# Optimization experiments

Hardware: AMD Instinct MI355X
Metric: run time of the kernel (lower is better)

## Reference

```python
import math
import jax, jax.numpy as jnp
from jax import lax

D_MODEL = 1024
BATCH = 16
SEQ = 2048
DEPTH = 4

HEAD_DIM = 64
N_HEADS_MIX = D_MODEL // HEAD_DIM
N_FOX = N_HEADS_MIX // 2
N_MOBA = N_HEADS_MIX - N_FOX
FOX_W = N_FOX * HEAD_DIM
MOBA_W = N_MOBA * HEAD_DIM
IN_COLS = 3 * FOX_W + N_FOX + 3 * MOBA_W
FOX_Q_BLOCK = 128
MOBA_BLOCK = 256
MOBA_TOPK = 3
MOBA_Q_CHUNK = 16
N_BUCKETS = 32
MAX_DISTANCE = 128
N_MEM = 256
N_CROSS_HEADS = 4
CROSS_HEAD_DIM = D_MODEL // N_CROSS_HEADS
N_EXPERTS = 32
TOP_K = 4
D_EXPERT = D_MODEL
SWIGLU_LIMIT = 7.0
SWIGLU_ALPHA = 1.702
EXPERT_BLOCK = 128
DEEPNORM_ALPHA = (2 * DEPTH) ** 0.25
DEEPNORM_BETA = (8 * DEPTH) ** -0.25
LN_EPS = 1e-5


def layer_norm(x, g, b):
    x32 = x.astype(jnp.float32)
    mu = jnp.mean(x32, axis=-1, keepdims=True)
    var = jnp.mean(jnp.square(x32 - mu), axis=-1, keepdims=True)
    y = (x32 - mu) * lax.rsqrt(var + LN_EPS)
    return (y * g.astype(jnp.float32) + b.astype(jnp.float32)).astype(x.dtype)


def split_heads(t, n_heads, head_dim):
    B, S, _ = t.shape
    return t.reshape(B, S, n_heads, head_dim).transpose(0, 2, 1, 3)


def merge_heads(t):
    B, H, S, d = t.shape
    return t.transpose(0, 2, 1, 3).reshape(B, S, H * d)


def t5_bucket(dist):
    max_exact = N_BUCKETS // 2
    n = jnp.maximum(dist, 0)
    nf = jnp.maximum(n, 1).astype(jnp.float32)
    large = max_exact + (jnp.log(nf / max_exact) / math.log(MAX_DISTANCE / max_exact)
                         * (N_BUCKETS - max_exact)).astype(jnp.int32)
    large = jnp.minimum(large, N_BUCKETS - 1)
    return jnp.where(n < max_exact, n, large)


def fox_attention(q, k, v, log_f):
    B, H, S, d = q.shape
    c = jnp.cumsum(log_f, axis=-1)
    scale = d ** -0.5
    kpos = jnp.arange(S)

    def block(i):
        start = i * FOX_Q_BLOCK
        qb = lax.dynamic_slice_in_dim(q, start, FOX_Q_BLOCK, axis=2)
        cb = lax.dynamic_slice_in_dim(c, start, FOX_Q_BLOCK, axis=2)
        qpos = start + jnp.arange(FOX_Q_BLOCK)
        logits = jnp.einsum('bhqd,bhkd->bhqk', qb, k,
                            preferred_element_type=jnp.float32) * scale
        logits = logits + cb[..., :, None] - c[..., None, :]
        logits = jnp.where(kpos[None, :] <= qpos[:, None], logits, -jnp.inf)
        p = jax.nn.softmax(logits, axis=-1)
        return jnp.einsum('bhqk,bhkd->bhqd', p.astype(v.dtype), v)

    out = lax.map(block, jnp.arange(S // FOX_Q_BLOCK))
    return jnp.moveaxis(out, 0, 2).reshape(B, H, S, d)


def moba_attention(q, k, v, rel_bias):
    B, H, S, d = q.shape
    nblk = -(-S // MOBA_BLOCK)
    pad = nblk * MOBA_BLOCK - S
    kp = jnp.pad(k, ((0, 0), (0, 0), (0, pad), (0, 0)))
    vp = jnp.pad(v, ((0, 0), (0, 0), (0, pad), (0, 0)))
    kb = kp.reshape(B, H, nblk, MOBA_BLOCK, d)
    vb = vp.reshape(B, H, nblk, MOBA_BLOCK, d)
    kmean = jnp.mean(kb.astype(jnp.float32), axis=3)
    n_sel = min(MOBA_TOPK, nblk)
    scale = d ** -0.5
    bias_tab = rel_bias.T.astype(jnp.float32)
    bidx = jnp.arange(B)[:, None, None, None]
    hidx = jnp.arange(H)[None, :, None, None]
    hidx5 = jnp.arange(H)[None, :, None, None, None]
    offs = jnp.arange(MOBA_BLOCK)

    def chunk(ci):
        start = ci * MOBA_Q_CHUNK
        qc = lax.dynamic_slice_in_dim(q, start, MOBA_Q_CHUNK, axis=2)
        qpos = start + jnp.arange(MOBA_Q_CHUNK)
        own = start // MOBA_BLOCK
        gate = jnp.einsum('bhcd,bhnd->bhcn', qc.astype(jnp.float32), kmean)
        gate = jnp.where(jnp.arange(nblk) < own, gate, -jnp.inf)
        gval, sel = lax.top_k(gate, n_sel)
        sel_ok = gval > -jnp.inf
        ks = kb[bidx, hidx, sel]
        vs = vb[bidx, hidx, sel]
        lg_sel = jnp.einsum('bhcd,bhcnkd->bhcnk', qc, ks,
                            preferred_element_type=jnp.float32) * scale
        dist_sel = qpos[None, None, :, None, None] - (sel[..., None] * MOBA_BLOCK + offs)
        lg_sel = lg_sel + bias_tab[hidx5, t5_bucket(dist_sel)]
        lg_sel = jnp.where(sel_ok[..., None], lg_sel, -jnp.inf)
        k_own = lax.dynamic_slice_in_dim(kp, own * MOBA_BLOCK, MOBA_BLOCK, axis=2)
        v_own = lax.dynamic_slice_in_dim(vp, own * MOBA_BLOCK, MOBA_BLOCK, axis=2)
        lg_own = jnp.einsum('bhcd,bhkd->bhck', qc, k_own,
                            preferred_element_type=jnp.float32) * scale
        dist_own = qpos[:, None] - (own * MOBA_BLOCK + offs)[None, :]
        lg_own = lg_own + bias_tab[:, t5_bucket(dist_own)][None]
        lg_own = jnp.where(dist_own >= 0, lg_own, -jnp.inf)
        logits = jnp.concatenate(
            [lg_sel.reshape(B, H, MOBA_Q_CHUNK, n_sel * MOBA_BLOCK), lg_own], axis=-1)
        p = jax.nn.softmax(logits, axis=-1).astype(v.dtype)
        p_sel = p[..., :n_sel * MOBA_BLOCK].reshape(B, H, MOBA_Q_CHUNK, n_sel, MOBA_BLOCK)
        p_own = p[..., n_sel * MOBA_BLOCK:]
        return (jnp.einsum('bhcnk,bhcnkd->bhcd', p_sel, vs)
                + jnp.einsum('bhck,bhkd->bhcd', p_own, v_own))

    out = lax.map(chunk, jnp.arange(S // MOBA_Q_CHUNK))
    return jnp.moveaxis(out, 0, 2).reshape(B, H, S, d)


def hybrid_mixer(x, w_in, b_forget, w_out, rel_bias):
    proj = jnp.einsum('bsd,de->bse', x, w_in)
    cuts = [FOX_W, 2 * FOX_W, 3 * FOX_W, 3 * FOX_W + N_FOX,
            3 * FOX_W + N_FOX + MOBA_W, 3 * FOX_W + N_FOX + 2 * MOBA_W]
    q_f, k_f, v_f, f_logit, q_m, k_m, v_m = jnp.split(proj, cuts, axis=-1)
    log_f = jax.nn.log_sigmoid((f_logit + b_forget).astype(jnp.float32))
    log_f = log_f.transpose(0, 2, 1)
    o_f = fox_attention(split_heads(q_f, N_FOX, HEAD_DIM), split_heads(k_f, N_FOX, HEAD_DIM),
                        split_heads(v_f, N_FOX, HEAD_DIM), log_f)
    o_m = moba_attention(split_heads(q_m, N_MOBA, HEAD_DIM), split_heads(k_m, N_MOBA, HEAD_DIM),
                         split_heads(v_m, N_MOBA, HEAD_DIM), rel_bias)
    o = merge_heads(jnp.concatenate([o_f, o_m.astype(o_f.dtype)], axis=1))
    return jnp.einsum('bse,ed->bsd', o, w_out)


def memory_cross_attention(x, mem, w_q, w_k, w_v, w_o):
    q = split_heads(jnp.einsum('bsd,de->bse', x, w_q), N_CROSS_HEADS, CROSS_HEAD_DIM)
    k = split_heads(jnp.einsum('bmd,de->bme', mem, w_k), N_CROSS_HEADS, CROSS_HEAD_DIM)
    v = split_heads(jnp.einsum('bmd,de->bme', mem, w_v), N_CROSS_HEADS, CROSS_HEAD_DIM)
    logits = jnp.einsum('bhsd,bhmd->bhsm', q, k,
                        preferred_element_type=jnp.float32) * CROSS_HEAD_DIM ** -0.5
    p = jax.nn.softmax(logits, axis=-1).astype(v.dtype)
    o = merge_heads(jnp.einsum('bhsm,bhmd->bhsd', p, v))
    return jnp.einsum('bse,ed->bsd', o, w_o)


def moe_ffn(x, w_router, b_router, w_gate_up, b_gate_up, w_down, b_down):
    B, S, D = x.shape
    T = B * S
    TK = T * TOP_K
    xt = x.reshape(T, D)
    logits = (xt @ w_router + b_router).astype(jnp.float32)
    top_val, top_idx = lax.top_k(logits, TOP_K)
    gates = jax.nn.softmax(top_val, axis=-1)
    e_flat = top_idx.reshape(-1)
    order = jnp.argsort(e_flat)
    e_sorted = e_flat[order]
    counts = jnp.zeros((N_EXPERTS,), jnp.int32).at[e_flat].add(1)
    padded = ((counts + EXPERT_BLOCK - 1) // EXPERT_BLOCK) * EXPERT_BLOCK
    start = jnp.cumsum(counts) - counts
    pend = jnp.cumsum(padded)
    pstart = pend - padded
    rank = jnp.arange(TK, dtype=jnp.int32) - start[e_sorted]
    dest = jnp.zeros((TK,), jnp.int32).at[order].set(pstart[e_sorted] + rank)
    n_blocks = -(-TK // EXPERT_BLOCK) + N_EXPERTS
    n_pad = n_blocks * EXPERT_BLOCK
    slot_token = jnp.full((n_pad,), T, jnp.int32).at[dest].set(
        jnp.arange(TK, dtype=jnp.int32) // TOP_K)
    x_pad = jnp.concatenate([xt, jnp.zeros((1, D), xt.dtype)], axis=0)
    xs = x_pad[slot_token].reshape(n_blocks, EXPERT_BLOCK, D)
    block_expert = jnp.minimum(
        jnp.searchsorted(pend, jnp.arange(n_blocks, dtype=jnp.int32) * EXPERT_BLOCK, side='right'),
        N_EXPERTS - 1)

    def expert_block(args):
        xb, e = args
        h = xb @ w_gate_up[e] + b_gate_up[e]
        g, u = h[:, :D_EXPERT], h[:, D_EXPERT:]
        g = jnp.minimum(g, SWIGLU_LIMIT)
        u = jnp.clip(u, -SWIGLU_LIMIT, SWIGLU_LIMIT)
        glu = g * jax.nn.sigmoid(g * SWIGLU_ALPHA)
        return ((u + 1.0) * glu) @ w_down[e] + b_down[e]

    ys = lax.map(expert_block, (xs, block_expert)).reshape(n_pad, D)
    y = jnp.einsum('tkd,tk->td', ys[dest].reshape(T, TOP_K, D), gates.astype(ys.dtype))
    return y.reshape(B, S, D)


def setup_inputs(seed: int = 0) -> dict:
    key = jax.random.key(seed)
    ks = jax.random.split(key, 24)
    D, L, F, E = D_MODEL, DEPTH, D_EXPERT, N_EXPERTS
    beta = DEEPNORM_BETA

    def nrm(k, shape, scale):
        return jax.random.normal(k, shape, jnp.float32) * scale

    col_scale = jnp.concatenate([
        jnp.ones((2 * FOX_W,), jnp.float32), jnp.full((FOX_W,), beta, jnp.float32),
        jnp.ones((N_FOX + 2 * MOBA_W,), jnp.float32), jnp.full((MOBA_W,), beta, jnp.float32)])
    return {
        "x": nrm(ks[0], (BATCH, SEQ, D), 1.0),
        "mem": nrm(ks[1], (BATCH, N_MEM, D), 1.0),
        "w_in": nrm(ks[2], (L, D, IN_COLS), D ** -0.5) * col_scale,
        "b_forget": 3.0 + nrm(ks[3], (L, N_FOX), 1.0),
        "w_mix_out": nrm(ks[4], (L, D, D), beta * D ** -0.5),
        "rel_bias": nrm(ks[5], (N_BUCKETS, N_MOBA), 0.5),
        "ln1_g": 1.0 + nrm(ks[6], (L, D), 0.02),
        "ln1_b": nrm(ks[7], (L, D), 0.02),
        "w_cq": nrm(ks[8], (L, D, D), D ** -0.5),
        "w_ck": nrm(ks[9], (L, D, D), D ** -0.5),
        "w_cv": nrm(ks[10], (L, D, D), beta * D ** -0.5),
        "w_co": nrm(ks[11], (L, D, D), beta * D ** -0.5),
        "ln2_g": 1.0 + nrm(ks[12], (L, D), 0.02),
        "ln2_b": nrm(ks[13], (L, D), 0.02),
        "w_router": nrm(ks[14], (L, D, E), D ** -0.5),
        "b_router": nrm(ks[15], (L, E), 0.01),
        "w_gate_up": nrm(ks[16], (L, E, D, 2 * F), beta * D ** -0.5),
        "b_gate_up": nrm(ks[17], (L, E, 2 * F), 0.01),
        "w_down": nrm(ks[18], (L, E, F, D), beta * F ** -0.5),
        "b_down": nrm(ks[19], (L, E, D), 0.01),
        "ln3_g": 1.0 + nrm(ks[20], (L, D), 0.02),
        "ln3_b": nrm(ks[21], (L, D), 0.02),
    }


def reference(x, mem, w_in, b_forget, w_mix_out, rel_bias, ln1_g, ln1_b,
              w_cq, w_ck, w_cv, w_co, ln2_g, ln2_b,
              w_router, b_router, w_gate_up, b_gate_up, w_down, b_down,
              ln3_g, ln3_b):
    for l in range(DEPTH):
        h = hybrid_mixer(x, w_in[l], b_forget[l], w_mix_out[l], rel_bias)
        x = layer_norm(DEEPNORM_ALPHA * x + h, ln1_g[l], ln1_b[l])
        h = memory_cross_attention(x, mem, w_cq[l], w_ck[l], w_cv[l], w_co[l])
        x = layer_norm(DEEPNORM_ALPHA * x + h, ln2_g[l], ln2_b[l])
        h = moe_ffn(x, w_router[l], b_router[l], w_gate_up[l], b_gate_up[l],
                    w_down[l], b_down[l])
        x = layer_norm(DEEPNORM_ALPHA * x + h, ln3_g[l], ln3_b[l])
    return x
```

## Files before the change

kernel.hip:

```cpp
#include <hip/hip_runtime.h>
#include <cstdio>
#include <cstdint>
#include <cmath>

#define GAS __attribute__((address_space(1)))
#define LAS __attribute__((address_space(3)))
typedef unsigned short bf16_t;
typedef short bf16x8 __attribute__((ext_vector_type(8)));
typedef float f32x4 __attribute__((ext_vector_type(4)));
typedef float f32x2 __attribute__((ext_vector_type(2)));
typedef float f32x16 __attribute__((ext_vector_type(16)));
typedef unsigned u32x4 __attribute__((ext_vector_type(4)));
typedef unsigned u32x2 __attribute__((ext_vector_type(2)));
typedef short s16x4 __attribute__((ext_vector_type(4)));

constexpr int NB = 16, SEQ = 2048, DM = 1024, NL = 4, T = NB * SEQ;
constexpr int NMEM = 256, TM = NB * NMEM;
constexpr int NE = 32, TOPK = 4, TK = T * TOPK;
constexpr int IN_COLS = 3080, IN_N = 3072;
constexpr int FCOL = 1536;
constexpr float LN_EPS = 1e-5f;
constexpr float DN_ALPHA = 1.681792830507429f;
constexpr float LOG2E = 1.4426950408889634f;
constexpr float C2_ATT = 0.125f * LOG2E;
constexpr float C2_CROSS = 0.0625f * LOG2E;
constexpr int ECAP = 32768;
constexpr int MAXTILES = 544;

__device__ __forceinline__ unsigned cvt_pk_bf16(float lo, float hi) { unsigned r; asm volatile("v_cvt_pk_bf16_f32 %0, %1, %2" : "=v"(r) : "v"(lo), "v"(hi)); return r; }
__device__ __forceinline__ float bf2f(unsigned short b) { return __uint_as_float((unsigned)b << 16); }
#include <hip/hip_bf16.h>
typedef GAS unsigned gu32;
typedef GAS unsigned long long gu64;
#define RLX_AGENT __ATOMIC_RELAXED, __HIP_MEMORY_SCOPE_AGENT
namespace pg8 {
constexpr int BM = 256, BK = 64, HALF = 128, HTB = HALF * BK * 2  , STAGE_BYTES = 8 * HTB, NXCD = 8, WGM = 8;

__host__ __device__ __forceinline__ int lds_byte(int r, int c) { const int st = (r >> 4) * 2 + (c >> 5), rr = r & 15, cc = c & 31, ob = rr * 64 + cc * 2; return st * 1024 + (ob ^ (((ob >> 9) & 1) << 5)); }
__host__ __device__ __forceinline__ void stage_rc(int b, int& R, int& C) { const int st = b / 1024, sb = b % 1024, swz = sb ^ (((sb >> 9) & 1) << 5); R = (st >> 1) * 16 + swz / 64; C = (st & 1) * 32 + (swz % 64) / 2; }
__host__ __device__ __forceinline__ int perm32(int rho) { const int n = rho >> 4, i = rho & 15; return 8 * (i >> 2) + 4 * n + (i & 3); }

struct Unit { long abyte, bbyte; int orow, ocol, aux, grow, gcnt; };
struct Gemm { const bf16_t* A; const bf16_t* Bt; int lda, ldb, K; const int* gtok; };

__device__ __forceinline__ int xcd_chunk(int L, int nwg) { const int q = nwg / NXCD, r = nwg % NXCD, xcd = L % NXCD, off = L / NXCD; return (xcd < r ? xcd * (q + 1) : r * (q + 1) + (xcd - r) * q) + off; }

template <int MODE> struct GridOrder {
    int nM, nN, nwg, G, c, lda, ldb;
    __device__ __forceinline__ void init(int nM_, int nN_, int G_, int c_, int lda_, int ldb_) { nM = nM_; nN = nN_; nwg = nM * nN; G = G_; c = c_; lda = lda_; ldb = ldb_; }
    __device__ __forceinline__ bool next(int i, Unit& u) const {
        const long L = (long)i * G + c; if (L >= nwg) return false;
        const int wgid = xcd_chunk((int)L, nwg);
// ... 648 lines not shown
    GAS f32x4* o = (GAS f32x4*)p + lane;
#pragma unroll
    for (int j = 0; j < 4; ++j) o[64 * j] = v[j];
}
__device__ __forceinline__ void row_store_bf16(bf16_t* p, int lane, const f32x4 (&v)[4]) {
    GAS u32x2* o = (GAS u32x2*)p + lane;
#pragma unroll
    for (int j = 0; j < 4; ++j) { u32x2 w; w.x = cvt_pk_bf16(v[j][0], v[j][1]); w.y = cvt_pk_bf16(v[j][2], v[j][3]); o[64 * j] = w; }
}
__device__ __forceinline__ void row_layernorm(f32x4 (&v)[4], const f32x4 (&g)[4], const f32x4 (&b)[4]) {
    float s = 0.f;
#pragma unroll
    for (int j = 0; j < 4; ++j) s += (v[j][0] + v[j][1]) + (v[j][2] + v[j][3]);
    const float mean = wave_sum(s) * (1.f / DM); float s2 = 0.f;
#pragma unroll
    for (int j = 0; j < 4; ++j) { v[j] = v[j] - mean; s2 += (v[j][0] * v[j][0] + v[j][1] * v[j][1]) + (v[j][2] * v[j][2] + v[j][3] * v[j][3]); }
    const float rstd = 1.f / sqrtf(wave_sum(s2) * (1.f / DM) + LN_EPS);
#pragma unroll
    for (int j = 0; j < 4; ++j) v[j] = v[j] * rstd * g[j] + b[j];
}
template <int H, int MASK, int N> __device__ __forceinline__ void bfly_step(float (&v)[N], int lane) {
    const bool up = (lane & MASK) != 0;
#pragma unroll
    for (int i = 0; i < H; ++i) { const float a = v[i], b = v[i + H]; const float send = up ? a : b, keep = up ? b : a; v[i] = keep + __shfl_xor(send, MASK); }
}
__device__ __forceinline__ void butterfly64(float (&v)[64], int lane) { bfly_step<32, 32>(v, lane); bfly_step<16, 16>(v, lane); bfly_step<8, 8>(v, lane); bfly_step<4, 4>(v, lane); bfly_step<2, 2>(v, lane); bfly_step<1, 1>(v, lane); }
__device__ __forceinline__ void butterfly32(float (&v)[32], int lane) { bfly_step<16, 32>(v, lane); bfly_step<8, 16>(v, lane); bfly_step<4, 8>(v, lane); bfly_step<2, 4>(v, lane); bfly_step<1, 2>(v, lane); v[0] += __shfl_xor(v[0], 1); }
template <int E> __device__ __forceinline__ void thin_dot(const f32x4 (&xn)[4][4], const LAS float* w, int ws, int lane, float (&acc)[4 * E]) {
#pragma unroll
    for (int i = 0; i < 4 * E; ++i) acc[i] = 0.f;
#pragma unroll
    for (int e = 0; e < E; ++e)
#pragma unroll
        for (int j = 0; j < 4; ++j) { const f32x4 wv = *(const LAS f32x4*)(w + e * ws + 4 * lane + 256 * j);
#pragma unroll
            for (int r = 0; r < 4; ++r) { float a = acc[r * E + e]; a = fmaf(xn[r][j][0], wv[0], a); a = fmaf(xn[r][j][1], wv[1], a); a = fmaf(xn[r][j][2], wv[2], a); a = fmaf(xn[r][j][3], wv[3], a); acc[r * E + e] = a; } }
}
__device__ __forceinline__ float log_sigmoid(float z) { const float a = fabsf(z); return fminf(z, 0.f) - log1pf(__expf(-a)); }

__device__ __forceinline__ void forget_rows(const f32x4 (&xn)[4][4], const LAS float* wf, const float* bf, float* logf, int t0, int lane) {
    float acc[32]; thin_dot<8>(xn, wf, 1024, lane, acc); butterfly32(acc, lane);
    const int r = lane >> 4, h = (lane >> 1) & 7, t = t0 + r;
    if ((lane & 1) == 0) logf[(size_t)((t >> 11) * 8 + h) * SEQ + (t & (SEQ - 1))] = log_sigmoid(acc[0] + bf[h]);
}
__device__ __forceinline__ void load_wf(const float* w_in_l, LAS float* wf, int tid) {
    for (int idx = tid; idx < 8192; idx += NWAVES * 64) { const int k = idx >> 3, h = idx & 7; wf[h * 1024 + k] = w_in_l[(size_t)k * IN_COLS + FCOL + h]; }
}

template <int MAPK> __device__ __forceinline__ int wt_map(int n) {
    if (MAPK == 0) return n;
    if (MAPK == 1) return n < FCOL ? n : (n < FCOL + 8 ? -1 : n - 8);
    return ((n & 1023) >> 7) * 256 + (n >> 10) * 128 + (n & 127);
}
template <int MAPK> __device__ __forceinline__ void transpose_item(const float* W, int K, int N, bf16_t* WT, LAS float* scr, int item, int lane) {
    const int nblk = (N + 31) / 32, kb = item / nblk, nb = item % nblk, k0 = 64 * kb, n0 = 32 * nb;
    const int nn = n0 + (lane & 31);
#pragma unroll 8
    for (int i = 0; i < 32; ++i) { const int kk = 2 * i + (lane >> 5); scr[kk * 33 + (lane & 31)] = (nn < N) ? W[(size_t)(k0 + kk) * N + nn] : 0.f; }
    LDS_WAIT(); asm volatile("" ::: "memory");
    const int c = lane & 7;
#pragma unroll
    for (int j = 0; j < 4; ++j) { const int nl = (lane >> 3) + 8 * j, n = n0 + nl; const int dr = wt_map<MAPK>(n); const LAS float* s = scr + (8 * c) * 33 + nl;
        u32x4 o; o.x = cvt_pk_bf16(s[0 * 33], s[1 * 33]); o.y = cvt_pk_bf16(s[2 * 33], s[3 * 33]); o.z = cvt_pk_bf16(s[4 * 33], s[5 * 33]); o.w = cvt_pk_bf16(s[6 * 33], s[7 * 33]);
        if (n < N && dr >= 0) *(GAS u32x4*)(WT + (size_t)dr * K + k0 + 8 * c) = o; }
    LDS_WAIT(); asm volatile("" ::: "memory");
}
constexpr size_t MiB = 1u << 20;
constexpr size_t WS_CTL = 0, CTL_ZERO_BYTES = 1 * MiB;
constexpr size_t WS_WIN = 2 * MiB, WS_WO = 26 * MiB, WS_WCQ = 34 * MiB, WS_WCK = 42 * MiB, WS_WCV = 50 * MiB, WS_WCO = 58 * MiB;
constexpr size_t WS_WGU = 66 * MiB, WS_WD = 578 * MiB;
constexpr size_t WS_XB = 834 * MiB, WS_Q = 898 * MiB, WS_K = 962 * MiB, WS_V = 1026 * MiB;
constexpr size_t WS_MEMB = 1090 * MiB, WS_KC = 1098 * MiB, WS_VT = 1130 * MiB;
constexpr size_t WS_LOGF = 1162 * MiB, WS_KB = 1163 * MiB, WS_KPART = 1164 * MiB;
constexpr size_t WS_ASGE = 1165 * MiB, WS_ASGR = WS_ASGE + 512 * 1024, WS_ASGG = 1166 * MiB;
constexpr size_t WS_STOK = 1167 * MiB;
constexpr size_t WS_ACT = 1171 * MiB, WS_YEXP = 1443 * MiB, WS_END = 1715 * MiB;
static_assert(WS_ACT + (size_t)MAXTILES * 256 * DM * 2 <= WS_YEXP && WS_YEXP + (size_t)MAXTILES * 256 * DM * 2 <= WS_END, "d_ws map");
constexpr int CW_TMO = 0, CW_CODE = 1;
constexpr int CW_BAR = 4096;
constexpr int CW_CNT = 16384;
static_assert((CW_CNT + NL * NE * 64) * 4 <= (int)CTL_ZERO_BYTES && CW_BAR + XCD_BAR_WORDS <= CW_CNT, "CTL words inside the memset region");
constexpr int RING_OFF = 0, RING_BYTES = 131072;
constexpr int XCH_OFF = RING_BYTES;
constexpr int MOE_OFF = XCH_OFF + 8192;
constexpr int ARGT_OFF = MOE_OFF + 288;
constexpr int MISC_OFF = MOE_OFF + 512;
constexpr int LDS_BYTES = 147456;
static_assert(MISC_OFF + 128 <= LDS_BYTES, "LDS map");
constexpr int NPHASE = 2 + 12 * NL;

struct Args { const float* in[22]; float* out; unsigned char* ws; int ph_lo, ph_hi; };

struct KVOrder {
    int G, c;
    __device__ __forceinline__ bool next(int i, pg8::Unit& u) const {
        const long L = (long)i * G + c; if (L >= 512) return false;
        const int wgid = pg8::xcd_chunk((int)L, 512), l = wgid >> 7, r = wgid & 127, kind = r >> 6, rr = r & 63;
        const int pm = kind ? (rr & 3) : (rr & 15), pn = kind ? (rr >> 2) : (rr >> 4);
        u.abyte = (long)(kind ? WS_WCV + (size_t)l * 2 * MiB : WS_MEMB) + (long)pm * 256 * DM * 2;
        u.bbyte = (long)(kind ? WS_MEMB : WS_WCK + (size_t)l * 2 * MiB) + (long)pn * 256 * DM * 2;
        u.orow = pm * 256; u.ocol = pn * 256; u.aux = l * 2 + kind; u.grow = 0; u.gcnt = 256; return true;
    }
};
struct EpiKV {
    static constexpr bool PERM = true;
    bf16_t* KC; bf16_t* VT;
    __device__ __forceinline__ void operator()(const f32x4 (&acc)[2][2][4][2], const pg8::Unit& u, const pg8::EpiCtx& c) const {
        const int l = u.aux >> 1, kind = u.aux & 1, ldc = kind ? TM : DM;
        bf16_t* O = (kind ? VT : KC) + (size_t)l * TM * DM;
        const int row0 = u.orow + c.wr * 64 + c.fr, col0 = u.ocol + c.wc * 32 + 8 * c.fq;
#pragma unroll
        for (int ai = 0; ai < 2; ++ai)
#pragma unroll
            for (int m = 0; m < 4; ++m) { bf16_t* rowp = O + (size_t)(row0 + ai * 128 + m * 16) * ldc + col0;
#pragma unroll
                for (int bj = 0; bj < 2; ++bj) { const f32x4 v0 = acc[ai][bj][m][0], v1 = acc[ai][bj][m][1];
                    u32x4 w; w.x = cvt_pk_bf16(v0[0], v0[1]); w.y = cvt_pk_bf16(v0[2], v0[3]); w.z = cvt_pk_bf16(v1[0], v1[1]); w.w = cvt_pk_bf16(v1[2], v1[3]);
                    *(u32x4*)(rowp + bj * 128) = w; } }
    }
};

#define PHASE_TID() int lane_; asm volatile("v_mbcnt_lo_u32_b32 %0, -1, 0\n\tv_mbcnt_hi_u32_b32 %0, -1, %0" : "=v"(lane_)); const int lane = lane_; const int wave = wave0; const int ptid = wave * 64 + lane; (void)lane; (void)wave; (void)ptid
__device__ __forceinline__ const float* argp(const LAS unsigned long long* tab, int i) {
    const unsigned long long v = tab[i]; const unsigned lo = __builtin_amdgcn_readfirstlane((unsigned)v), hi = __builtin_amdgcn_readfirstlane((unsigned)(v >> 32));
    return (const float*)(((unsigned long long)hi << 32) | lo);
}
__global__ void __launch_bounds__(NWAVES * 64, 2) skel_fwd(Args args) {
    extern __shared__ __attribute__((aligned(16))) unsigned char lds_raw[];
    LAS unsigned char* lds = (LAS unsigned char*)lds_raw;
    volatile LAS unsigned* MISC = (volatile LAS unsigned*)(lds + MISC_OFF);
    const int G = gridDim.x; const int bx = blockIdx.x; const int vcu = (G % 8 == 0) ? (bx % 8) * (G / 8) + bx / 8 : bx;
    const int lo = args.ph_lo, hi = args.ph_hi;
    const int wave0 = __builtin_amdgcn_readfirstlane((int)threadIdx.x >> 6);
    LAS unsigned long long* ARGT = (LAS unsigned long long*)(lds + ARGT_OFF);
    { const int tid0 = threadIdx.x;
      for (int u = tid0; u < (LDS_BYTES - XCH_OFF) / 4; u += NWAVES * 64) ((LAS unsigned*)(lds + XCH_OFF))[u] = 0u;
      __syncthreads();
      if (tid0 == 0) {
#pragma unroll
          for (int i = 0; i < 22; ++i) ARGT[i] = (unsigned long long)args.in[i];
          ARGT[22] = (unsigned long long)args.out; ARGT[23] = (unsigned long long)args.ws; }
      __syncthreads(); }
    if (hi - lo > 1) { const XcdBarrier b0 = xcd_barrier_post((unsigned*)(args.ws + WS_CTL) + CW_BAR, MISC + 8); if (threadIdx.x == 0) MISC[10] = b0.x; }
    __syncthreads();
#ifndef PHASE_MASK
#define PHASE_MASK 0xFFFF
#endif
#define PH_ON(kind) (((PHASE_MASK) >> (kind)) & 1)
#define IN(k) (lo <= (k) && (k) < hi)
#define BOTH(k) (IN(k) && IN((k) + 1))
#define SEAM(k) do { if (BOTH(k)) { XcdBarrier b_; b_.bar = (unsigned*)WSP() + CW_BAR; b_.x = (unsigned)__builtin_amdgcn_readfirstlane((int)MISC[10]); b_.st = MISC + 8; xcd_barrier(b_); } } while (0)
#define ARGF(i) argp(ARGT, (i))
#define WSP() ((unsigned char*)ARGF(23))
    LAS int* TP = (LAS int*)(lds + MOE_OFF); LAS int* CNT = TP + 40;
    LAS unsigned char* xch = lds + XCH_OFF;
    const int NGW = G * NWAVES;

    if (PH_ON(0) && IN(0)) {
        PHASE_TID(); unsigned char* ws = WSP(); const int gw = vcu * NWAVES + wave;
        const float* x_in = ARGF(0); const float* mem = ARGF(1); const float* w_in = ARGF(2); const float* b_forget = ARGF(3); const float* w_mix_out = ARGF(4);
        const float* w_cq = ARGF(8); const float* w_ck = ARGF(9); const float* w_cv = ARGF(10); const float* w_co = ARGF(11); const float* w_gate_up = ARGF(16); const float* w_down = ARGF(18);
        LAS float* scr = (LAS float*)(lds + RING_OFF + wave * 16384);
        constexpr int I_IN = 16 * 97, I_SQ = 16 * 32, I_GU = 16 * 64, PER_L = I_IN + 5 * I_SQ + NE * I_GU + NE * I_SQ;
        for (int it = gw; it < NL * PER_L; it += NGW) {
            const int l = it / PER_L; int r = it % PER_L;
            if (r < I_IN) { transpose_item<1>(w_in + (size_t)l * DM * IN_COLS, DM, IN_COLS, (bf16_t*)(ws + WS_WIN) + (size_t)l * IN_N * DM, scr, r, lane); continue; } r -= I_IN;
            if (r < 5 * I_SQ) { const int which = r / I_SQ, item = r % I_SQ;
                const float* W = (which == 0 ? w_mix_out : which == 1 ? w_cq : which == 2 ? w_ck : which == 3 ? w_cv : w_co) + (size_t)l * DM * DM;
                bf16_t* WT = (bf16_t*)(ws + (which == 0 ? WS_WO : which == 1 ? WS_WCQ : which == 2 ? WS_WCK : which == 3 ? WS_WCV : WS_WCO)) + (size_t)l * DM * DM;
                transpose_item<0>(W, DM, DM, WT, scr, item, lane); continue; } r -= 5 * I_SQ;
            if (r < NE * I_GU) { const int e = r / I_GU, item = r % I_GU;
                transpose_item<2>(w_gate_up + (size_t)(l * NE + e) * DM * 2048, DM, 2048, (bf16_t*)(ws + WS_WGU) + (size_t)(l * NE + e) * 2048 * DM, scr, item, lane); continue; } r -= NE * I_GU;
            { const int e = r / I_SQ, item = r % I_SQ;
                transpose_item<0>(w_down + (size_t)(l * NE + e) * DM * DM, DM, DM, (bf16_t*)(ws + WS_WD) + (size_t)(l * NE + e) * DM * DM, scr, item, lane); }
        }
        __syncthreads();
        LAS float* wf = (LAS float*)(lds + RING_OFF);
        load_wf(w_in, wf, ptid);
        __syncthreads();
        bf16_t* XB = (bf16_t*)(ws + WS_XB); float* LOGF = (float*)(ws + WS_LOGF); bf16_t* MEMB = (bf16_t*)(ws + WS_MEMB);
        for (int rg = gw; rg < T / 16; rg += NGW)
            for (int g4 = 0; g4 < 4; ++g4) { const int t0 = rg * 16 + g4 * 4; f32x4 xn[4][4];
#pragma unroll
                for (int r = 0; r < 4; ++r) { row_load(x_in + (size_t)(t0 + r) * DM, lane, xn[r]); row_store_bf16(XB + (size_t)(t0 + r) * DM, lane, xn[r]); }
                forget_rows(xn, wf, b_forget, LOGF, t0, lane); }
        for (int m = gw; m < TM; m += NGW) { f32x4 v[4]; row_load(mem + (size_t)m * DM, lane, v); row_store_bf16(MEMB + (size_t)m * DM, lane, v); }
        __syncthreads();
        SEAM(0);
    }
    if (PH_ON(1) && IN(1)) {
        PHASE_TID(); unsigned char* ws = WSP();
        pg8::Gemm g{(const bf16_t*)ws, (const bf16_t*)ws, DM, DM, DM, nullptr}; KVOrder S{G, bx}; EpiKV E{(bf16_t*)(ws + WS_KC), (bf16_t*)(ws + WS_VT)};
        pg8::gemm_phase<EpiKV, KVOrder, false, true>(ptid, lds + RING_OFF, xch, g, S, E);
        SEAM(1);
    }
    for (int l = 0; l < NL; ++l) {
        const int pb = 2 + 12 * l;
        if (PH_ON(2) && IN(pb + 0)) {
            PHASE_TID(); unsigned char* ws = WSP();
            { float* LOGF = (float*)(ws + WS_LOGF); float* KBIAS = (float*)(ws + WS_KB);
              for (int sq = bx; sq < NB * 8; sq += G) {
                const f32x4 v = *(const f32x4*)(LOGF + (size_t)sq * SEQ + ptid * 4);
                const float p0 = v[0], p1 = p0 + v[1], p2 = p1 + v[2], p3 = p2 + v[3];
                float inc = p3;
#pragma unroll
                for (int o = 1; o < 64; o <<= 1) { const float n = __shfl_up(inc, o); if (lane >= o) inc += n; }
                LAS float* wt = (LAS float*)xch;
                if (lane == 63) wt[wave] = inc;
                __syncthreads();
                float off = inc - p3;
                for (int w = 0; w < wave; ++w) off += wt[w];
                f32x4 o; o[0] = -(off + p0) * LOG2E; o[1] = -(off + p1) * LOG2E; o[2] = -(off + p2) * LOG2E; o[3] = -(off + p3) * LOG2E;
                *(f32x4*)(KBIAS + (size_t)sq * SEQ + ptid * 4) = o;
                __syncthreads();
              } }
            pg8::Gemm g{(const bf16_t*)(ws + WS_XB), (const bf16_t*)(ws + WS_WIN) + (size_t)l * IN_N * DM, DM, DM, DM, nullptr};
            pg8::GridOrder<0> S; S.init(T / 256, IN_N / 256, G, bx, DM, DM);
            pg8::EpiQKV E{(bf16_t*)(ws + WS_Q), (bf16_t*)(ws + WS_K), (bf16_t*)(ws + WS_V), (float*)(ws + WS_KPART)};
            pg8::gemm_phase<pg8::EpiQKV, pg8::GridOrder<0>, false, true>(ptid, lds + RING_OFF, xch, g, S, E);
            SEAM(pb + 0);
        }
        if (PH_ON(3) && IN(pb + 1)) {
            PHASE_TID(); unsigned char* ws = WSP();
            const attn_body::AttnTensors AT{(const attn_body::bf16*)(ws + WS_Q), (const attn_body::bf16*)(ws + WS_K), (const attn_body::bf16*)(ws + WS_V), (attn_body::bf16*)(ws + WS_Q)};
            const attn_body::StaticOrder S(G, vcu);
            attn_body::attn_phase<attn_body::StaticOrder>(ptid, (char*)lds_raw + RING_OFF, AT, S, (const float*)(ws + WS_KB), (const float*)(ws + WS_KPART), ARGF(5));
            SEAM(pb + 1);
        }
        if (PH_ON(4) && IN(pb + 2)) {
            PHASE_TID(); unsigned char* ws = WSP(); float* X = (float*)ARGF(22);
            pg8::Gemm g{(const bf16_t*)(ws + WS_Q), (const bf16_t*)(ws + WS_WO) + (size_t)l * DM * DM, DM, DM, DM, nullptr};
            pg8::GridOrder<0> S; S.init(T / 256, DM / 256, G, bx, DM, DM);
            pg8::EpiResid E{l == 0 ? ARGF(0) : (const float*)X, X};
            pg8::gemm_phase<pg8::EpiResid, pg8::GridOrder<0>, false, true>(ptid, lds + RING_OFF, xch, g, S, E);
            SEAM(pb + 2);
        }
        if (PH_ON(5) && IN(pb + 3)) {
            PHASE_TID(); unsigned char* ws = WSP(); float* X = (float*)ARGF(22); bf16_t* XB = (bf16_t*)(ws + WS_XB); const int gw = vcu * NWAVES + wave;
            f32x4 gg[4], bb[4]; row_load(ARGF(6) + (size_t)l * DM, lane, gg); row_load(ARGF(7) + (size_t)l * DM, lane, bb);
            for (int rg = gw; rg < T / 16; rg += NGW)
                for (int r = 0; r < 16; ++r) { const size_t t = (size_t)rg * 16 + r; f32x4 v[4]; row_load(X + t * DM, lane, v); row_layernorm(v, gg, bb);
                    row_store_f32(X + t * DM, lane, v); row_store_bf16(XB + t * DM, lane, v); }
            SEAM(pb + 3);
        }
        if (PH_ON(6) && IN(pb + 4)) {
            PHASE_TID(); unsigned char* ws = WSP();
            pg8::Gemm g{(const bf16_t*)(ws + WS_XB), (const bf16_t*)(ws + WS_WCQ) + (size_t)l * DM * DM, DM, DM, DM, nullptr};
            pg8::GridOrder<0> S; S.init(T / 256, DM / 256, G, bx, DM, DM);
            pg8::EpiBf16S E{(bf16_t*)(ws + WS_Q), DM, C2_CROSS, nullptr, 0, 1};
            pg8::gemm_phase<pg8::EpiBf16S, pg8::GridOrder<0>, false, true>(ptid, lds + RING_OFF, xch, g, S, E);
            SEAM(pb + 4);
        }
        if (PH_ON(7) && IN(pb + 5)) {
            PHASE_TID(); unsigned char* ws = WSP();
            pg8::Gemm g{(const bf16_t*)(ws + WS_Q), (const bf16_t*)(ws + WS_KC) + (size_t)l * TM * DM, DM, DM, 256, nullptr};
            pg8::GridOrder<1> S; S.init(T / 256, 4, G, bx, DM, DM);
            pg8::EpiSoftmax E{(bf16_t*)(ws + WS_K)};
            pg8::gemm_phase<pg8::EpiSoftmax, pg8::GridOrder<1>, false, true>(ptid, lds + RING_OFF, xch, g, S, E);
            SEAM(pb + 5);
        }
        if (PH_ON(8) && IN(pb + 6)) {
            PHASE_TID(); unsigned char* ws = WSP();
            pg8::Gemm g{(const bf16_t*)(ws + WS_K), (const bf16_t*)(ws + WS_VT) + (size_t)l * TM * DM, DM, TM, 256, nullptr};
            pg8::GridOrder<2> S; S.init(T / 256, 4, G, bx, DM, TM);
            pg8::EpiBf16S E{(bf16_t*)(ws + WS_V), DM, 1.0f, nullptr, 0, 1};
            pg8::gemm_phase<pg8::EpiBf16S, pg8::GridOrder<2>, false, true>(ptid, lds + RING_OFF, xch, g, S, E);
            SEAM(pb + 6);
        }
        if (PH_ON(9) && IN(pb + 7)) {
            PHASE_TID(); unsigned char* ws = WSP(); float* X = (float*)ARGF(22);
            pg8::Gemm g{(const bf16_t*)(ws + WS_V), (const bf16_t*)(ws + WS_WCO) + (size_t)l * DM * DM, DM, DM, DM, nullptr};
            pg8::GridOrder<0> S; S.init(T / 256, DM / 256, G, bx, DM, DM);
            pg8::EpiResid E{X, X};
            pg8::gemm_phase<pg8::EpiResid, pg8::GridOrder<0>, false, true>(ptid, lds + RING_OFF, xch, g, S, E);
            SEAM(pb + 7);
        }
        if (PH_ON(10) && IN(pb + 8)) {
            PHASE_TID(); unsigned char* ws = WSP(); float* X = (float*)ARGF(22); bf16_t* XB = (bf16_t*)(ws + WS_XB); const int gw = vcu * NWAVES + wave; gu32* ctl = (gu32*)ws;
            const float* w_router = ARGF(14); const float* b_router = ARGF(15); const float* ln2_g = ARGF(12); const float* ln2_b = ARGF(13);
            int* ASGE = (int*)(ws + WS_ASGE); int* ASGR = (int*)(ws + WS_ASGR); float* ASGG = (float*)(ws + WS_ASGG); int* STOK = (int*)(ws + WS_STOK);
            const int tid = ptid;
            constexpr int RWS = 1028;
            LAS float* wl = (LAS float*)(lds + RING_OFF);
            LAS int* sE = (LAS int*)(lds + RING_OFF + NE * RWS * 4); LAS float* sG = (LAS float*)(sE + 512); LAS int* cntw = (LAS int*)(sG + 512); LAS int* basew = cntw + 256;
            { const float* wr_l = w_router + (size_t)l * DM * NE;
              for (int idx = tid; idx < DM * NE / 4; idx += NWAVES * 64) { const int k = idx >> 3, e4 = (idx & 7) * 4; const f32x4 w4 = *(const f32x4*)(wr_l + (size_t)k * NE + e4);
                  wl[(e4 + 0) * RWS + k] = w4[0]; wl[(e4 + 1) * RWS + k] = w4[1]; wl[(e4 + 2) * RWS + k] = w4[2]; wl[(e4 + 3) * RWS + k] = w4[3]; } }
            __syncthreads();
            gu32* cnt_l = ctl + CW_CNT + l * NE * 64;
            for (int rg = gw; rg < T / 16; rg += NGW) {
#pragma unroll 1
                for (int g4 = 0; g4 < 4; ++g4) {
                    int lo_ = lane; asm volatile("" : "+v"(lo_));
                    const int t0 = rg * 16 + g4 * 4; f32x4 xn[4][4];
                    { f32x4 gg[4], bb[4]; row_load(ln2_g + (size_t)l * DM, lo_, gg); row_load(ln2_b + (size_t)l * DM, lo_, bb);
#pragma unroll
                      for (int r = 0; r < 4; ++r) { const size_t t = (size_t)(t0 + r); row_load(X + t * DM, lo_, xn[r]); row_layernorm(xn[r], gg, bb);
                          row_store_f32(X + t * DM, lo_, xn[r]); row_store_bf16(XB + t * DM, lo_, xn[r]); } }
                    float vv[4]; const int eb = (lo_ >> 1) & 7;
#pragma unroll
                    for (int c = 0; c < 4; ++c) { const LAS float* wlo = wl + c * 8 * RWS; asm volatile("" : "+v"(wlo));
                        float acc[32]; thin_dot<8>(xn, wlo, RWS, lo_, acc); butterfly32(acc, lo_); vv[c] = acc[0] + b_router[l * NE + c * 8 + eb]; }
                    float topv[4]; int tope[4];
#pragma unroll
                    for (int k = 0; k < 4; ++k) { float bv = vv[0]; int be = eb;
#pragma unroll
                        for (int c = 1; c < 4; ++c) { if (vv[c] > bv) { bv = vv[c]; be = c * 8 + eb; } }
#pragma unroll
                        for (int o = 1; o < 16; o <<= 1) { const float ov = __shfl_xor(bv, o); const int oe = __shfl_xor(be, o); const bool take = (ov > bv) || (ov == bv && oe < be); bv = take ? ov : bv; be = take ? oe : be; }
                        topv[k] = bv; tope[k] = be;
#pragma unroll
                        for (int c = 0; c < 4; ++c) if (be == c * 8 + eb) vv[c] = -INFINITY; }
                    const float p1 = __expf(topv[1] - topv[0]), p2 = __expf(topv[2] - topv[0]), p3 = __expf(topv[3] - topv[0]); const float rs = 1.0f / (1.0f + p1 + p2 + p3);
                    const int kk = lo_ & 15;
                    if (kk < 4) { const int me = kk == 0 ? tope[0] : kk == 1 ? tope[1] : kk == 2 ? tope[2] : tope[3]; const float mg = (kk == 0 ? 1.0f : kk == 1 ? p1 : kk == 2 ? p2 : p3) * rs;
                        const int slot = wave * 64 + (g4 * 4 + (lo_ >> 4)) * 4 + kk; sE[slot] = me; sG[slot] = mg; }
                }
                LDS_WAIT();
                int lq_ = lane; asm volatile("" : "+v"(lq_));
                const int my_e = sE[wave * 64 + lq_]; const float my_g = sG[wave * 64 + lq_]; const int my_t = rg * 16 + (lq_ >> 2);
                int lr = 0, mycnt = 0;
#pragma unroll 1
                for (int e = 0; e < NE; ++e) { const unsigned long long m = __ballot(my_e == e); if (my_e == e) lr = __popcll(m & ((1ull << lq_) - 1ull)); if (lq_ == e) mycnt = __popcll(m); }
                if (lq_ < NE) cntw[wave * NE + lq_] = mycnt;
                __syncthreads();
                int tq_ = tid; asm volatile("" : "+v"(tq_));
                if (tq_ < NE) { int tot = 0; int c8[NWAVES];
#pragma unroll
                    for (int w = 0; w < NWAVES; ++w) { c8[w] = cntw[w * NE + tq_]; tot += c8[w]; }
                    int base = 0; if (tot > 0) base = (int)__hip_atomic_fetch_add(cnt_l + tq_ * 64, (unsigned)tot, __ATOMIC_RELAXED, __HIP_MEMORY_SCOPE_AGENT);
#pragma unroll
                    for (int w = 0; w < NWAVES; ++w) { basew[w * NE + tq_] = base; base += c8[w]; } }
                __syncthreads();
                const int rank = basew[wave * NE + my_e] + lr;
                ASGE[(size_t)my_t * 4 + (lq_ & 3)] = my_e; ASGR[(size_t)my_t * 4 + (lq_ & 3)] = rank; ASGG[(size_t)my_t * 4 + (lq_ & 3)] = my_g;
                STOK[(size_t)my_e * ECAP + rank] = my_t;
                __syncthreads();
            }
            SEAM(pb + 8);
        }
        if ((PH_ON(11) && IN(pb + 9)) || (PH_ON(12) && IN(pb + 10)) || (PH_ON(13) && IN(pb + 11))) {
            PHASE_TID(); gu32* ctl = (gu32*)WSP();
            __syncthreads();
            if (ptid < NE) CNT[ptid] = (int)__hip_atomic_load(ctl + CW_CNT + (l * NE + ptid) * 64, __ATOMIC_RELAXED, __HIP_MEMORY_SCOPE_AGENT);
            __syncthreads();
            if (ptid == 0) { int a = 0; for (int e = 0; e < NE; ++e) { TP[e] = a; a += (CNT[e] + 255) >> 8; } TP[NE] = a; }
            __syncthreads();
        }
        if (PH_ON(11) && IN(pb + 9)) {
            PHASE_TID(); unsigned char* ws = WSP();
            pg8::Gemm g{(const bf16_t*)(ws + WS_XB), (const bf16_t*)(ws + WS_WGU) + (size_t)l * NE * 2048 * DM, DM, DM, DM, (const int*)(ws + WS_STOK)};
            pg8::MoeOrder<8, true> S; S.init(TP, CNT, G, bx);
            pg8::EpiSwiglu E{(bf16_t*)(ws + WS_ACT), ARGF(17) + (size_t)l * NE * 2048};
            pg8::gemm_phase<pg8::EpiSwiglu, pg8::MoeOrder<8, true>, true, true>(ptid, lds + RING_OFF, xch, g, S, E);
            SEAM(pb + 9);
        }
        if (PH_ON(12) && IN(pb + 10)) {
            PHASE_TID(); unsigned char* ws = WSP();
            pg8::Gemm g{(const bf16_t*)(ws + WS_ACT), (const bf16_t*)(ws + WS_WD) + (size_t)l * NE * DM * DM, DM, DM, DM, nullptr};
            pg8::MoeOrder<4, false> S; S.init(TP, CNT, G, bx);
            pg8::EpiBf16S E{(bf16_t*)(ws + WS_YEXP), DM, 1.0f, ARGF(19) + (size_t)l * NE * DM, DM, 256};
            pg8::gemm_phase<pg8::EpiBf16S, pg8::MoeOrder<4, false>, false, true>(ptid, lds + RING_OFF, xch, g, S, E);
            SEAM(pb + 10);
        }
        if (PH_ON(13) && IN(pb + 11)) {
            PHASE_TID(); unsigned char* ws = WSP(); float* X = (float*)ARGF(22); const int gw = vcu * NWAVES + wave;
            bf16_t* XB = (bf16_t*)(ws + WS_XB); const int* ASGE = (const int*)(ws + WS_ASGE); const int* ASGR = (const int*)(ws + WS_ASGR); const float* ASGG = (const float*)(ws + WS_ASGG);
            const bf16_t* YEXP = (const bf16_t*)(ws + WS_YEXP); float* LOGF = (float*)(ws + WS_LOGF); const float* b_forget = ARGF(3);
            LAS float* wf = (LAS float*)(lds + RING_OFF);
            if (l + 1 < NL) { load_wf(ARGF(2) + (size_t)(l + 1) * DM * IN_COLS, wf, ptid); __syncthreads(); }
            f32x4 gg[4], bb[4]; row_load(ARGF(20) + (size_t)l * DM, lane, gg); row_load(ARGF(21) + (size_t)l * DM, lane, bb);
            for (int rg = gw; rg < T / 16; rg += NGW)
                for (int g4 = 0; g4 < 4; ++g4) { const int t0 = rg * 16 + g4 * 4; f32x4 xn[4][4];
#pragma unroll
                    for (int r = 0; r < 4; ++r) { const size_t t = (size_t)(t0 + r); row_load(X + t * DM, lane, xn[r]);
#pragma unroll
                        for (int j = 0; j < 4; ++j) xn[r][j] = xn[r][j] * DN_ALPHA;
#pragma unroll
                        for (int k = 0; k < 4; ++k) { const int e = ASGE[t * 4 + k], rk = ASGR[t * 4 + k]; const float gt = ASGG[t * 4 + k];
                            const GAS u32x2* yr = (const GAS u32x2*)(YEXP + ((size_t)TP[e] * 256 + rk) * DM) + lane;
#pragma unroll
                            for (int j = 0; j < 4; ++j) { const u32x2 w = yr[64 * j];
                                xn[r][j][0] += gt * __uint_as_float(w.x << 16); xn[r][j][1] += gt * __uint_as_float(w.x & 0xffff0000u);
                                xn[r][j][2] += gt * __uint_as_float(w.y << 16); xn[r][j][3] += gt * __uint_as_float(w.y & 0xffff0000u); } }
                        row_layernorm(xn[r], gg, bb); row_store_f32(X + t * DM, lane, xn[r]); row_store_bf16(XB + t * DM, lane, xn[r]); }
                    if (l + 1 < NL) forget_rows(xn, wf, b_forget + (l + 1) * 8, LOGF, t0, lane); }
            __syncthreads();
            SEAM(pb + 11);
        }
    }
#undef IN
#undef BOTH
#undef SEAM
}

#ifndef MK_PER_PHASE
#define MK_PER_PHASE 0
#endif
extern "C" void kernel_launch(void* const* d_in, const int* in_sizes, int n_in, void* d_out, int out_size, void* d_ws, size_t ws_size, hipStream_t stream) {
    static int grid = 0;
    if (grid == 0) {
        if (n_in != 22 || in_sizes[0] != T * DM || out_size != T * DM || ws_size < WS_END) {
            fprintf(stderr, "kernel_launch: built for 22 inputs, x/out of %d floats, >= %zu bytes of workspace; got n_in %d, in0 %d, out %d, ws %zu; nothing launched\n", T * DM, (size_t)WS_END, n_in, n_in > 0 ? in_sizes[0] : -1, out_size, ws_size); grid = -1; return; }
        int dev = 0, cus = 0, per_cu = 0;
        if (hipGetDevice(&dev) != hipSuccess || hipDeviceGetAttribute(&cus, hipDeviceAttributeMultiprocessorCount, dev) != hipSuccess) { fprintf(stderr, "kernel_launch: device query failed\n"); grid = -1; return; }
        if (hipFuncSetAttribute((const void*)skel_fwd, hipFuncAttributeMaxDynamicSharedMemorySize, LDS_BYTES) != hipSuccess) { fprintf(stderr, "kernel_launch: hipFuncSetAttribute failed\n"); grid = -1; return; }
        if (hipOccupancyMaxActiveBlocksPerMultiprocessor(&per_cu, (const void*)skel_fwd, NWAVES * 64, LDS_BYTES) != hipSuccess || per_cu < 1)
            fprintf(stderr, "kernel_launch: note: occupancy query reports %d workgroups per CU\n", per_cu);
        (void)hipGetLastError();
        grid = cus;
    }
    if (grid < 0) return;
    if (hipMemsetAsync((char*)d_ws + WS_CTL, 0, CTL_ZERO_BYTES, stream) != hipSuccess) { fprintf(stderr, "kernel_launch: memset failed\n"); return; }
    Args a{};
    for (int i = 0; i < 22; ++i) a.in[i] = (const float*)d_in[i];
    a.out = (float*)d_out; a.ws = (unsigned char*)d_ws;
#if MK_PER_PHASE
    for (int p = 0; p < NPHASE; ++p) { a.ph_lo = p; a.ph_hi = p + 1; hipLaunchKernelGGL(skel_fwd, dim3(grid), dim3(NWAVES * 64), LDS_BYTES, stream, a); }
// ... 7 lines not shown
```

Baseline: 9.406 ms.

## Widen weight-transpose tiles to 64x64 with vector loads; redirect attention output buffer

The prologue weight transpose now handles 64x64 tiles instead of 64x32. Each wave loads float4 vectors, writes them transposed into a padded LDS tile and emits eight 16-byte bf16 stores per lane, which cuts the number of work items and the scalar global loads. The attention output is now written to the XB buffer rather than back into the Q buffer, and the output projection reads from XB. A REPEAT_MASK macro is also added so individual phases can be re-run for timing; it defaults to off.

```diff
diff --git a/kernel.hip b/kernel.hip
--- a/kernel.hip
+++ b/kernel.hip
@@ -1,3 +1,4 @@
+#define REPEAT_MASK 0
 #include <hip/hip_runtime.h>
 #include <cstdio>
 #include <cstdint>
@@ -752,16 +753,22 @@
     if (MAPK == 1) return n < FCOL ? n : (n < FCOL + 8 ? -1 : n - 8);
     return ((n & 1023) >> 7) * 256 + (n >> 10) * 128 + (n & 127);
 }
+constexpr int TR_TILE_BYTES = 64 * 65 * 4;
 template <int MAPK> __device__ __forceinline__ void transpose_item(const float* W, int K, int N, bf16_t* WT, LAS float* scr, int item, int lane) {
-    const int nblk = (N + 31) / 32, kb = item / nblk, nb = item % nblk, k0 = 64 * kb, n0 = 32 * nb;
-    const int nn = n0 + (lane & 31);
-#pragma unroll 8
-    for (int i = 0; i < 32; ++i) { const int kk = 2 * i + (lane >> 5); scr[kk * 33 + (lane & 31)] = (nn < N) ? W[(size_t)(k0 + kk) * N + nn] : 0.f; }
+    const int nblk = (N + 63) / 64, kb = item / nblk, nb = item % nblk, k0 = 64 * kb, n0 = 64 * nb;
+    const int n4 = (lane & 15) * 4, kr = lane >> 4;
+    const bool ok = (n0 + n4) < N;
+    const GAS f32x4* src = (const GAS f32x4*)(W + (size_t)(k0 + kr) * N + n0 + n4);
+    f32x4 v[16];
+#pragma unroll
+    for (int i = 0; i < 16; ++i) v[i] = ok ? src[(size_t)i * N] : (f32x4){0.f, 0.f, 0.f, 0.f};
+#pragma unroll
+    for (int i = 0; i < 16; ++i) { const int k = 4 * i + kr; scr[(n4 + 0) * 65 + k] = v[i][0]; scr[(n4 + 1) * 65 + k] = v[i][1]; scr[(n4 + 2) * 65 + k] = v[i][2]; scr[(n4 + 3) * 65 + k] = v[i][3]; }
     LDS_WAIT(); asm volatile("" ::: "memory");
     const int c = lane & 7;
 #pragma unroll
-    for (int j = 0; j < 4; ++j) { const int nl = (lane >> 3) + 8 * j, n = n0 + nl; const int dr = wt_map<MAPK>(n); const LAS float* s = scr + (8 * c) * 33 + nl;
-        u32x4 o; o.x = cvt_pk_bf16(s[0 * 33], s[1 * 33]); o.y = cvt_pk_bf16(s[2 * 33], s[3 * 33]); o.z = cvt_pk_bf16(s[4 * 33], s[5 * 33]); o.w = cvt_pk_bf16(s[6 * 33], s[7 * 33]);
+    for (int j = 0; j < 8; ++j) { const int nl = (lane >> 3) + 8 * j, n = n0 + nl; const int dr = wt_map<MAPK>(n); const LAS float* s = scr + nl * 65 + 8 * c;
+        u32x4 o; o.x = cvt_pk_bf16(s[0], s[1]); o.y = cvt_pk_bf16(s[2], s[3]); o.z = cvt_pk_bf16(s[4], s[5]); o.w = cvt_pk_bf16(s[6], s[7]);
         if (n < N && dr >= 0) *(GAS u32x4*)(WT + (size_t)dr * K + k0 + 8 * c) = o; }
     LDS_WAIT(); asm volatile("" ::: "memory");
 }
@@ -785,6 +792,7 @@
 constexpr int MOE_OFF = XCH_OFF + 8192;
 constexpr int ARGT_OFF = MOE_OFF + 288;
 constexpr int MISC_OFF = MOE_OFF + 512;
+static_assert(8 * TR_TILE_BYTES <= MOE_OFF, "prologue transpose tiles");
 constexpr int LDS_BYTES = 147456;
 static_assert(MISC_OFF + 128 <= LDS_BYTES, "LDS map");
 constexpr int NPHASE = 2 + 12 * NL;
@@ -847,6 +855,10 @@
 #define PHASE_MASK 0xFFFF
 #endif
 #define PH_ON(kind) (((PHASE_MASK) >> (kind)) & 1)
+#ifndef REPEAT_MASK
+#define REPEAT_MASK 0
+#endif
+#define REP(kind) for (int rep_ = 0; rep_ <= (((REPEAT_MASK) >> (kind)) & 1); ++rep_)
 #define IN(k) (lo <= (k) && (k) < hi)
 #define BOTH(k) (IN(k) && IN((k) + 1))
 #define SEAM(k) do { if (BOTH(k)) { XcdBarrier b_; b_.bar = (unsigned*)WSP() + CW_BAR; b_.x = (unsigned)__builtin_amdgcn_readfirstlane((int)MISC[10]); b_.st = MISC + 8; xcd_barrier(b_); } } while (0)
@@ -856,12 +868,12 @@
     LAS unsigned char* xch = lds + XCH_OFF;
     const int NGW = G * NWAVES;
 
-    if (PH_ON(0) && IN(0)) {
+    REP(0) if (PH_ON(0) && IN(0)) {
         PHASE_TID(); unsigned char* ws = WSP(); const int gw = vcu * NWAVES + wave;
         const float* x_in = ARGF(0); const float* mem = ARGF(1); const float* w_in = ARGF(2); const float* b_forget = ARGF(3); const float* w_mix_out = ARGF(4);
         const float* w_cq = ARGF(8); const float* w_ck = ARGF(9); const float* w_cv = ARGF(10); const float* w_co = ARGF(11); const float* w_gate_up = ARGF(16); const float* w_down = ARGF(18);
-        LAS float* scr = (LAS float*)(lds + RING_OFF + wave * 16384);
-        constexpr int I_IN = 16 * 97, I_SQ = 16 * 32, I_GU = 16 * 64, PER_L = I_IN + 5 * I_SQ + NE * I_GU + NE * I_SQ;
+        LAS float* scr = (LAS float*)(lds + RING_OFF + wave * TR_TILE_BYTES);
+        constexpr int I_IN = 16 * 49, I_SQ = 16 * 16, I_GU = 16 * 32, PER_L = I_IN + 5 * I_SQ + NE * I_GU + NE * I_SQ;
         for (int it = gw; it < NL * PER_L; it += NGW) {
             const int l = it / PER_L; int r = it % PER_L;
             if (r < I_IN) { transpose_item<1>(w_in + (size_t)l * DM * IN_COLS, DM, IN_COLS, (bf16_t*)(ws + WS_WIN) + (size_t)l * IN_N * DM, scr, r, lane); continue; } r -= I_IN;
@@ -888,7 +900,7 @@
         __syncthreads();
         SEAM(0);
     }
-    if (PH_ON(1) && IN(1)) {
+    REP(1) if (PH_ON(1) && IN(1)) {
         PHASE_TID(); unsigned char* ws = WSP();
         pg8::Gemm g{(const bf16_t*)ws, (const bf16_t*)ws, DM, DM, DM, nullptr}; KVOrder S{G, bx}; EpiKV E{(bf16_t*)(ws + WS_KC), (bf16_t*)(ws + WS_VT)};
         pg8::gemm_phase<EpiKV, KVOrder, false, true>(ptid, lds + RING_OFF, xch, g, S, E);
@@ -896,7 +908,7 @@
     }
     for (int l = 0; l < NL; ++l) {
         const int pb = 2 + 12 * l;
-        if (PH_ON(2) && IN(pb + 0)) {
+        REP(2) if (PH_ON(2) && IN(pb + 0)) {
             PHASE_TID(); unsigned char* ws = WSP();
             { float* LOGF = (float*)(ws + WS_LOGF); float* KBIAS = (float*)(ws + WS_KB);
               for (int sq = bx; sq < NB * 8; sq += G) {
@@ -920,22 +932,22 @@
             pg8::gemm_phase<pg8::EpiQKV, pg8::GridOrder<0>, false, true>(ptid, lds + RING_OFF, xch, g, S, E);
             SEAM(pb + 0);
         }
-        if (PH_ON(3) && IN(pb + 1)) {
+        REP(3) if (PH_ON(3) && IN(pb + 1)) {
             PHASE_TID(); unsigned char* ws = WSP();
-            const attn_body::AttnTensors AT{(const attn_body::bf16*)(ws + WS_Q), (const attn_body::bf16*)(ws + WS_K), (const attn_body::bf16*)(ws + WS_V), (attn_body::bf16*)(ws + WS_Q)};
+            const attn_body::AttnTensors AT{(const attn_body::bf16*)(ws + WS_Q), (const attn_body::bf16*)(ws + WS_K), (const attn_body::bf16*)(ws + WS_V), (attn_body::bf16*)(ws + WS_XB)};
             const attn_body::StaticOrder S(G, vcu);
             attn_body::attn_phase<attn_body::StaticOrder>(ptid, (char*)lds_raw + RING_OFF, AT, S, (const float*)(ws + WS_KB), (const float*)(ws + WS_KPART), ARGF(5));
             SEAM(pb + 1);
         }
-        if (PH_ON(4) && IN(pb + 2)) {
+        REP(4) if (PH_ON(4) && IN(pb + 2)) {
             PHASE_TID(); unsigned char* ws = WSP(); float* X = (float*)ARGF(22);
-            pg8::Gemm g{(const bf16_t*)(ws + WS_Q), (const bf16_t*)(ws + WS_WO) + (size_t)l * DM * DM, DM, DM, DM, nullptr};
+            pg8::Gemm g{(const bf16_t*)(ws + WS_XB), (const bf16_t*)(ws + WS_WO) + (size_t)l * DM * DM, DM, DM, DM, nullptr};
             pg8::GridOrder<0> S; S.init(T / 256, DM / 256, G, bx, DM, DM);
             pg8::EpiResid E{l == 0 ? ARGF(0) : (const float*)X, X};
             pg8::gemm_phase<pg8::EpiResid, pg8::GridOrder<0>, false, true>(ptid, lds + RING_OFF, xch, g, S, E);
             SEAM(pb + 2);
         }
-        if (PH_ON(5) && IN(pb + 3)) {
+        REP(5) if (PH_ON(5) && IN(pb + 3)) {
             PHASE_TID(); unsigned char* ws = WSP(); float* X = (float*)ARGF(22); bf16_t* XB = (bf16_t*)(ws + WS_XB); const int gw = vcu * NWAVES + wave;
             f32x4 gg[4], bb[4]; row_load(ARGF(6) + (size_t)l * DM, lane, gg); row_load(ARGF(7) + (size_t)l * DM, lane, bb);
             for (int rg = gw; rg < T / 16; rg += NGW)
@@ -943,7 +955,7 @@
                     row_store_f32(X + t * DM, lane, v); row_store_bf16(XB + t * DM, lane, v); }
             SEAM(pb + 3);
         }
-        if (PH_ON(6) && IN(pb + 4)) {
+        REP(6) if (PH_ON(6) && IN(pb + 4)) {
             PHASE_TID(); unsigned char* ws = WSP();
             pg8::Gemm g{(const bf16_t*)(ws + WS_XB), (const bf16_t*)(ws + WS_WCQ) + (size_t)l * DM * DM, DM, DM, DM, nullptr};
             pg8::GridOrder<0> S; S.init(T / 256, DM / 256, G, bx, DM, DM);
@@ -951,7 +963,7 @@
             pg8::gemm_phase<pg8::EpiBf16S, pg8::GridOrder<0>, false, true>(ptid, lds + RING_OFF, xch, g, S, E);
             SEAM(pb + 4);
         }
-        if (PH_ON(7) && IN(pb + 5)) {
+        REP(7) if (PH_ON(7) && IN(pb + 5)) {
             PHASE_TID(); unsigned char* ws = WSP();
             pg8::Gemm g{(const bf16_t*)(ws + WS_Q), (const bf16_t*)(ws + WS_KC) + (size_t)l * TM * DM, DM, DM, 256, nullptr};
             pg8::GridOrder<1> S; S.init(T / 256, 4, G, bx, DM, DM);
@@ -959,7 +971,7 @@
             pg8::gemm_phase<pg8::EpiSoftmax, pg8::GridOrder<1>, false, true>(ptid, lds + RING_OFF, xch, g, S, E);
             SEAM(pb + 5);
         }
-        if (PH_ON(8) && IN(pb + 6)) {
+        REP(8) if (PH_ON(8) && IN(pb + 6)) {
             PHASE_TID(); unsigned char* ws = WSP();
             pg8::Gemm g{(const bf16_t*)(ws + WS_K), (const bf16_t*)(ws + WS_VT) + (size_t)l * TM * DM, DM, TM, 256, nullptr};
             pg8::GridOrder<2> S; S.init(T / 256, 4, G, bx, DM, TM);
@@ -967,7 +979,7 @@
             pg8::gemm_phase<pg8::EpiBf16S, pg8::GridOrder<2>, false, true>(ptid, lds + RING_OFF, xch, g, S, E);
             SEAM(pb + 6);
         }
-        if (PH_ON(9) && IN(pb + 7)) {
+        REP(9) if (PH_ON(9) && IN(pb + 7)) {
             PHASE_TID(); unsigned char* ws = WSP(); float* X = (float*)ARGF(22);
             pg8::Gemm g{(const bf16_t*)(ws + WS_V), (const bf16_t*)(ws + WS_WCO) + (size_t)l * DM * DM, DM, DM, DM, nullptr};
             pg8::GridOrder<0> S; S.init(T / 256, DM / 256, G, bx, DM, DM);
@@ -975,7 +987,7 @@
             pg8::gemm_phase<pg8::EpiResid, pg8::GridOrder<0>, false, true>(ptid, lds + RING_OFF, xch, g, S, E);
             SEAM(pb + 7);
         }
-        if (PH_ON(10) && IN(pb + 8)) {
+        REP(10) if (PH_ON(10) && IN(pb + 8)) {
             PHASE_TID(); unsigned char* ws = WSP(); float* X = (float*)ARGF(22); bf16_t* XB = (bf16_t*)(ws + WS_XB); const int gw = vcu * NWAVES + wave; gu32* ctl = (gu32*)ws;
             const float* w_router = ARGF(14); const float* b_router = ARGF(15); const float* ln2_g = ARGF(12); const float* ln2_b = ARGF(13);
             int* ASGE = (int*)(ws + WS_ASGE); int* ASGR = (int*)(ws + WS_ASGR); float* ASGG = (float*)(ws + WS_ASGG); int* STOK = (int*)(ws + WS_STOK);
@@ -1047,7 +1059,7 @@
             if (ptid == 0) { int a = 0; for (int e = 0; e < NE; ++e) { TP[e] = a; a += (CNT[e] + 255) >> 8; } TP[NE] = a; }
             __syncthreads();
         }
-        if (PH_ON(11) && IN(pb + 9)) {
+        REP(11) if (PH_ON(11) && IN(pb + 9)) {
             PHASE_TID(); unsigned char* ws = WSP();
             pg8::Gemm g{(const bf16_t*)(ws + WS_XB), (const bf16_t*)(ws + WS_WGU) + (size_t)l * NE * 2048 * DM, DM, DM, DM, (const int*)(ws + WS_STOK)};
             pg8::MoeOrder<8, true> S; S.init(TP, CNT, G, bx);
@@ -1055,7 +1067,7 @@
             pg8::gemm_phase<pg8::EpiSwiglu, pg8::MoeOrder<8, true>, true, true>(ptid, lds + RING_OFF, xch, g, S, E);
             SEAM(pb + 9);
         }
-        if (PH_ON(12) && IN(pb + 10)) {
+        REP(12) if (PH_ON(12) && IN(pb + 10)) {
             PHASE_TID(); unsigned char* ws = WSP();
             pg8::Gemm g{(const bf16_t*)(ws + WS_ACT), (const bf16_t*)(ws + WS_WD) + (size_t)l * NE * DM * DM, DM, DM, DM, nullptr};
             pg8::MoeOrder<4, false> S; S.init(TP, CNT, G, bx);
@@ -1063,7 +1075,7 @@
             pg8::gemm_phase<pg8::EpiBf16S, pg8::MoeOrder<4, false>, false, true>(ptid, lds + RING_OFF, xch, g, S, E);
             SEAM(pb + 10);
         }
-        if (PH_ON(13) && IN(pb + 11)) {
+        REP(13) if (PH_ON(13) && IN(pb + 11)) {
             PHASE_TID(); unsigned char* ws = WSP(); float* X = (float*)ARGF(22); const int gw = vcu * NWAVES + wave;
             bf16_t* XB = (bf16_t*)(ws + WS_XB); const int* ASGE = (const int*)(ws + WS_ASGE); const int* ASGR = (const int*)(ws + WS_ASGR); const float* ASGG = (const float*)(ws + WS_ASGG);
             const bf16_t* YEXP = (const bf16_t*)(ws + WS_YEXP); float* LOGF = (float*)(ws + WS_LOGF); const float* b_forget = ARGF(3);
```

After: 8.345 ms. 11.3% less time.
